# Optimization experiments

Hardware: AMD Instinct MI355X
Metric: run time of the kernel (lower is better)

## Reference

```python
"""One inference step (DEPTH layers) of a hybrid streaming encoder: parallel stick-breaking attention and HGRN2 branches merged by per-channel sigmoid gates, wrapped in a macaron pair of half-step SwiGLU FFNs, with 16 Hymba-style meta tokens prepended to every new stream.

Inputs:
  x_prompt      (BATCH, SEQ, D_MODEL)       first SEQ frames of BATCH new streams
  x_sample      (DEC_BATCH, DEC_SEQ, D_MODEL) next frames of DEC_BATCH running streams
  cache_sb_k/v  (DEPTH, DEC_BATCH, N_META + PAST_LEN, SB_HEADS, SB_HEAD_DIM) stick-breaking K/V rows: 16 pinned meta rows followed by the newest PAST_LEN frames
  state_hgrn    (DEPTH, DEC_BATCH, HG_HEADS, HG_HEAD_DIM, HG_HEAD_DIM) HGRN2 recurrent state
  + weights (see setup_inputs)
Returns the tuple
  (y_prompt       (BATCH, SEQ, D_MODEL),
   y_sample       (DEC_BATCH, DEC_SEQ, D_MODEL),
   prompt_sb_k    (DEPTH, BATCH, N_META + SEQ, SB_HEADS, SB_HEAD_DIM)   meta rows then frame rows,
   prompt_sb_v    (DEPTH, BATCH, N_META + SEQ, SB_HEADS, SB_HEAD_DIM),
   prompt_hgrn    (DEPTH, BATCH, HG_HEADS, HG_HEAD_DIM, HG_HEAD_DIM)  final state,
   sample_sb_k    (DEPTH, DEC_BATCH, DEC_SEQ, SB_HEADS, SB_HEAD_DIM)   new rows,
   sample_sb_v    (DEPTH, DEC_BATCH, DEC_SEQ, SB_HEADS, SB_HEAD_DIM),
   sample_hgrn    (DEPTH, DEC_BATCH, HG_HEADS, HG_HEAD_DIM, HG_HEAD_DIM) updated state)
"""
import jax, jax.numpy as jnp
from jax import lax
import numpy as np

D_MODEL = 1024
BATCH = 4
SEQ = 4096
DEPTH = 1
DEC_BATCH = 8
DEC_SEQ = 32
PAST_LEN = 2048

CHUNK = 64
N_META = 16
Q_BLOCK = 128
SB_HEADS = 8
SB_HEAD_DIM = 64
SB_WIDTH = SB_HEADS * SB_HEAD_DIM
HG_HEADS = 4
HG_HEAD_DIM = 128
HG_WIDTH = HG_HEADS * HG_HEAD_DIM
D_FF = 2816
EPS = 1e-6
IN_SPLITS = [SB_WIDTH, SB_WIDTH, SB_WIDTH, HG_WIDTH, HG_WIDTH, HG_WIDTH, HG_WIDTH, D_MODEL, D_MODEL]
N_IN = sum(IN_SPLITS)


def rmsnorm(x, g):
    xf = x.astype(jnp.float32)
    y = xf * lax.rsqrt(jnp.mean(xf * xf, axis=-1, keepdims=True) + EPS)
    return (y * g.astype(jnp.float32)).astype(x.dtype)


def half_ffn(x, g, w_gate, w_up, w_down):
    h = rmsnorm(x, g)
    return x + 0.5 * ((jax.nn.silu(h @ w_gate) * (h @ w_up)) @ w_down)


def sb_block(q, k, v, q_idx, k_idx):
    z = jnp.einsum('bqhd,bkhd->bhqk', q.astype(jnp.float32), k.astype(jnp.float32)) * (SB_HEAD_DIM ** -0.5)
    strict = k_idx[None, :] < q_idx[:, None]
    log_stay = jnp.where(strict, jax.nn.log_sigmoid(-z), 0.0)
    after = lax.cumsum(log_stay, axis=3, reverse=True) - log_stay
    a = jnp.where(strict, jnp.exp(jax.nn.log_sigmoid(z) + after), 0.0)
    return jnp.einsum('bhqk,bkhd->bqhd', a, v.astype(jnp.float32))


def sb_prompt(q, k, v):
    B, L, H, D = q.shape
    Lp = -(-L // Q_BLOCK) * Q_BLOCK
    pad = ((0, 0), (0, Lp - L), (0, 0), (0, 0))
    qp, kp, vp = jnp.pad(q, pad), jnp.pad(k, pad), jnp.pad(v, pad)
    n = Lp // Q_BLOCK
    qb = jnp.moveaxis(qp.reshape(B, n, Q_BLOCK, H, D), 1, 0)
    starts = jnp.arange(n, dtype=jnp.int32) * Q_BLOCK
    k_idx = jnp.arange(Lp, dtype=jnp.int32)
    out = lax.map(lambda a: sb_block(a[0], kp, vp, a[1] + jnp.arange(Q_BLOCK, dtype=jnp.int32), k_idx), (qb, starts))
    return jnp.moveaxis(out, 0, 1).reshape(B, Lp, H, D)[:, :L]


def hgrn_chunk(S, q, k, iv, logf):
    T = q.shape[1]
    b = jnp.cumsum(logf, axis=1)
    causal = jnp.arange(T)[:, None] >= jnp.arange(T)[None, :]
    diff = b[:, :, None] - b[:, None, :]
    decay = jnp.exp(jnp.where(causal[None, :, :, None, None], diff, -jnp.inf))
    scores = jnp.einsum('bthk,bshk,btshk->bhts', q, k, decay)
    o = jnp.einsum('bhts,bshv->bthv', scores, iv) + jnp.einsum('bthk,bhkv->bthv', q * jnp.exp(b), S)
    b_last = b[:, -1]
    S_new = jnp.exp(b_last)[..., None] * S + jnp.einsum('bshk,bshv->bhkv', k * jnp.exp(b_last[:, None] - b), iv)
    return o, S_new


def hgrn_prompt(q, k, iv, logf):
    B, L, H, K = q.shape
    V = iv.shape[-1]
    S0 = jnp.zeros((B, H, K, V), jnp.float32)
    o_meta, S = hgrn_chunk(S0, q[:, :N_META], k[:, :N_META], iv[:, :N_META], logf[:, :N_META])
    n = (L - N_META) // CHUNK
    blk = lambda a: jnp.moveaxis(a[:, N_META:].reshape(B, n, CHUNK, H, a.shape[-1]), 1, 0)

    def step(S, xs):
        o, S2 = hgrn_chunk(S, *xs)
        return S2, o

    S, outs = lax.scan(step, S, (blk(q), blk(k), blk(iv), blk(logf)))
    o_rest = jnp.moveaxis(outs, 0, 1).reshape(B, n * CHUNK, H, V)
    return jnp.concatenate([o_meta, o_rest], axis=1), S


def hgrn_lower_bounds(logits):
    p = jax.nn.softmax(logits.astype(jnp.float32), axis=0)
    return jnp.cumsum(p, axis=0) - p[0]


def setup_inputs(seed: int = 0) -> dict:
    key = jax.random.key(seed)
    ks = jax.random.split(key, 32)
    nrm = lambda k, s, sc: jax.random.normal(k, s, jnp.float32) * sc
    gain = lambda k, s: 1.0 + 0.02 * jax.random.normal(k, s, jnp.float32)
    L_cache = N_META + PAST_LEN
    return {
        'x_prompt': nrm(ks[0], (BATCH, SEQ, D_MODEL), 1.0),
        'x_sample': nrm(ks[1], (DEC_BATCH, DEC_SEQ, D_MODEL), 1.0),
        'cache_sb_k': nrm(ks[2], (DEPTH, DEC_BATCH, L_cache, SB_HEADS, SB_HEAD_DIM), 1.0),
        'cache_sb_v': nrm(ks[3], (DEPTH, DEC_BATCH, L_cache, SB_HEADS, SB_HEAD_DIM), 1.0),
        'state_hgrn': nrm(ks[4], (DEPTH, DEC_BATCH, HG_HEADS, HG_HEAD_DIM, HG_HEAD_DIM), 0.5),
        'meta_tokens': nrm(ks[5], (N_META, D_MODEL), 1.0),
        'ffn1_norm': gain(ks[6], (DEPTH, D_MODEL)),
        'ffn1_w_gate': nrm(ks[7], (DEPTH, D_MODEL, D_FF), D_MODEL ** -0.5),
        'ffn1_w_up': nrm(ks[8], (DEPTH, D_MODEL, D_FF), D_MODEL ** -0.5),
        'ffn1_w_down': nrm(ks[9], (DEPTH, D_FF, D_MODEL), D_FF ** -0.5),
        'mix_norm': gain(ks[10], (DEPTH, D_MODEL)),
        'w_in': nrm(ks[11], (DEPTH, D_MODEL, N_IN), D_MODEL ** -0.5),
        'b_gate': nrm(ks[12], (DEPTH, 2 * D_MODEL), 0.02),
        'hg_lb_logits': nrm(ks[13], (DEPTH + 1, HG_WIDTH), 0.1),
        'hg_out_norm': gain(ks[14], (DEPTH, HG_WIDTH)),
        'w_branch_a': nrm(ks[15], (DEPTH, SB_WIDTH, D_MODEL), SB_WIDTH ** -0.5),
        'w_branch_b': nrm(ks[16], (DEPTH, HG_WIDTH, D_MODEL), HG_WIDTH ** -0.5),
        'w_out': nrm(ks[17], (DEPTH, D_MODEL, D_MODEL), D_MODEL ** -0.5),
        'ffn2_norm': gain(ks[18], (DEPTH, D_MODEL)),
        'ffn2_w_gate': nrm(ks[19], (DEPTH, D_MODEL, D_FF), D_MODEL ** -0.5),
        'ffn2_w_up': nrm(ks[20], (DEPTH, D_MODEL, D_FF), D_MODEL ** -0.5),
        'ffn2_w_down': nrm(ks[21], (DEPTH, D_FF, D_MODEL), D_FF ** -0.5),
        'final_norm': gain(ks[22], (D_MODEL,)),
    }


def reference(x_prompt, x_sample, cache_sb_k, cache_sb_v, state_hgrn, meta_tokens,
              ffn1_norm, ffn1_w_gate, ffn1_w_up, ffn1_w_down, mix_norm, w_in, b_gate,
              hg_lb_logits, hg_out_norm, w_branch_a, w_branch_b, w_out,
              ffn2_norm, ffn2_w_gate, ffn2_w_up, ffn2_w_down, final_norm):
    lower = hgrn_lower_bounds(hg_lb_logits)
    split_at = np.cumsum(IN_SPLITS)[:-1].tolist()

    def pre_mix(x, l):
        x = half_ffn(x, ffn1_norm[l], ffn1_w_gate[l], ffn1_w_up[l], ffn1_w_down[l])
        h = rmsnorm(x, mix_norm[l])
        B, L, _ = h.shape
        qa, ka, va, zf, ih, qh, g, ga, gb = jnp.split(h @ w_in[l], split_at, axis=-1)
        heads_a = lambda a: a.reshape(B, L, SB_HEADS, SB_HEAD_DIM)
        heads_b = lambda a: a.astype(jnp.float32).reshape(B, L, HG_HEADS, HG_HEAD_DIM)
        lb = lower[l + 1]
        f = lb + (1.0 - lb) * jax.nn.sigmoid(zf.astype(jnp.float32))
        hg = (heads_b(qh), heads_b(1.0 - f), heads_b(ih), heads_b(jnp.log(f)))
        gates = jax.nn.sigmoid((jnp.concatenate([ga, gb], -1) + b_gate[l]).astype(jnp.float32))
        return x, (heads_a(qa), heads_a(ka), heads_a(va)), hg, g, gates

    def post_mix(x, l, oa, ob, g, gates):
        B, L, _ = x.shape
        on = ob * lax.rsqrt(jnp.mean(ob * ob, axis=-1, keepdims=True) + EPS) * hg_out_norm[l].astype(jnp.float32).reshape(HG_HEADS, HG_HEAD_DIM)
        ob = (on * jax.nn.silu(g.astype(jnp.float32).reshape(B, L, HG_HEADS, HG_HEAD_DIM))).reshape(B, L, HG_WIDTH).astype(x.dtype)
        oa = oa.reshape(B, L, SB_WIDTH).astype(x.dtype)
        gates = gates.astype(x.dtype)
        merged = gates[..., :D_MODEL] * (oa @ w_branch_a[l]) + gates[..., D_MODEL:] * (ob @ w_branch_b[l])
        x = x + merged @ w_out[l]
        return half_ffn(x, ffn2_norm[l], ffn2_w_gate[l], ffn2_w_up[l], ffn2_w_down[l])

    Bp = x_prompt.shape[0]
    xp = jnp.concatenate([jnp.broadcast_to(meta_tokens.astype(x_prompt.dtype)[None], (Bp, N_META, D_MODEL)), x_prompt], axis=1)
    pk, pv, ps = [], [], []
    for l in range(DEPTH):
        xp, (qa, ka, va), hg, g, gates = pre_mix(xp, l)
        oa = sb_prompt(qa, ka, va)
        ob, S = hgrn_prompt(*hg)
        xp = post_mix(xp, l, oa, ob, g, gates)
        pk.append(ka)
        pv.append(va)
        ps.append(S)
    y_prompt = rmsnorm(xp, final_norm)[:, N_META:]

    xs = x_sample
    T = xs.shape[1]
    Lc = cache_sb_k.shape[2]
    q_idx = Lc + jnp.arange(T, dtype=jnp.int32)
    k_idx = jnp.arange(Lc + T, dtype=jnp.int32)
    sk, sv, ss = [], [], []
    for l in range(DEPTH):
        xs, (qa, ka, va), hg, g, gates = pre_mix(xs, l)
        kk = jnp.concatenate([cache_sb_k[l], ka.astype(cache_sb_k.dtype)], axis=1)
        vv = jnp.concatenate([cache_sb_v[l], va.astype(cache_sb_v.dtype)], axis=1)
        oa = sb_block(qa, kk, vv, q_idx, k_idx)
        ob, S = hgrn_chunk(state_hgrn[l].astype(jnp.float32), *hg)
        xs = post_mix(xs, l, oa, ob, g, gates)
        sk.append(ka)
        sv.append(va)
        ss.append(S)
    y_sample = rmsnorm(xs, final_norm)

    return (y_prompt, y_sample, jnp.stack(pk), jnp.stack(pv), jnp.stack(ps), jnp.stack(sk), jnp.stack(sv), jnp.stack(ss))
```

## Files before the change

kernel.hip:

```cpp
#include <hip/hip_runtime.h>
#include <hip/hip_cooperative_groups.h>
#include <cstdio>
#include <cstdint>
namespace cg = cooperative_groups;
namespace pg8 {
#define PG8_LAS __attribute__((address_space(3)))
typedef unsigned short bf16_t;
typedef short bf16x8 __attribute__((ext_vector_type(8)));
typedef float f32x4 __attribute__((ext_vector_type(4)));
typedef unsigned u32x4 __attribute__((ext_vector_type(4)));
constexpr int BM = 256, BK = 64, HALF = 128, HTB = HALF * BK * 2  , STAGE_BYTES = 8 * HTB, NXCD = 8, WGM = 8;

__host__ __device__ __forceinline__ int lds_byte(int r, int c) { const int st = (r >> 4) * 2 + (c >> 5), rr = r & 15, cc = c & 31, ob = rr * 64 + cc * 2; return st * 1024 + (ob ^ (((ob >> 9) & 1) << 5)); }
__host__ __device__ __forceinline__ void stage_rc(int b, int& R, int& C) { const int st = b / 1024, sb = b % 1024, swz = sb ^ (((sb >> 9) & 1) << 5); R = (st >> 1) * 16 + swz / 64; C = (st & 1) * 32 + (swz % 64) / 2; }
__host__ __device__ __forceinline__ int perm32(int rho) { const int n = rho >> 4, i = rho & 15; return 8 * (i >> 2) + 4 * n + (i & 3); }

struct Unit { int pm, pn, kc; };
struct Gemm { const bf16_t* A; const bf16_t* Bt; int M, N, K; };

struct StaticOrder {
    int nM, nN, nwg, G, c;
    __host__ __device__ void init(int M, int N, int G_, int c_) { nM = M / BM; nN = N / BM; nwg = nM * nN; G = G_; c = c_; }
    __host__ __device__ bool next(int i, Unit& u) const {
        const long L = (long)i * G + c; if (L >= nwg) return false;
        int wgid = (int)L; { const int q = nwg / NXCD, r = nwg % NXCD, xcd = wgid % NXCD, off = wgid / NXCD; wgid = (xcd < r ? xcd * (q + 1) : r * (q + 1) + (xcd - r) * q) + off; }
        const int nig = WGM * nN, gid = wgid / nig, fm = gid * WGM, gsz = (nM - fm) < WGM ? (nM - fm) : WGM;
        u.pm = fm + ((wgid % nig) % gsz); u.pn = (wgid % nig) / gsz; u.kc = -1; return true;
    }
    __device__ __forceinline__ void a_ready(const Unit&) const {}
    __device__ __forceinline__ void done(const Unit&) const {}
};

__device__ __forceinline__ unsigned cvt_pk_bf16(float lo, float hi) { unsigned r; asm volatile("v_cvt_pk_bf16_f32 %0, %1, %2" : "=v"(r) : "v"(lo), "v"(hi)); return r; }
struct TailOrder {
    StaticOrder so; int nmini, nkc, G, c;
    __host__ __device__ void init(int Mmain, int N, int G_, int c_, int nextra, int nkc_) { so.init(Mmain, N, G_, c_); G = G_; c = c_; nkc = nkc_; nmini = nextra * so.nN * nkc_; }
    __host__ __device__ bool next(int i, Unit& u) const {
        const int cm = c < so.nwg ? (so.nwg - c + G - 1) / G : 0; if (i < cm) return so.next(i, u);
        const int j = (i - cm) * G + c; if (j >= nmini) return false;
        u.kc = j % nkc; u.pn = (j / nkc) % so.nN; u.pm = so.nM + j / (nkc * so.nN); return true; }
    __device__ __forceinline__ void a_ready(const Unit&) const {}
    __device__ __forceinline__ void done(const Unit&) const {}
};
template <class Epi, class Sched, bool ALIGN_EPI = false, bool SP2 = false>
__device__ __forceinline__ void gemm_phase(PG8_LAS unsigned char* lds, const Gemm g, const Sched S, const Epi E) {
    int tid_l = threadIdx.x; asm volatile("" : "+v"(tid_l)); const int tid = tid_l, wid = __builtin_amdgcn_readfirstlane(tid >> 6), lane = tid & 63, wr = wid >> 2, wc = wid & 3, fr = lane & 15, fq = lane >> 4;
    const int K = g.K, nt = K / BK;
    unsigned voffA[2], voffB[2];
#pragma unroll
    for (int i = 0; i < 2; ++i) { int R, C; stage_rc(tid * 16 + i * 8192, R, C); const int Rb = Epi::PERM ? ((R & ~31) + perm32(R & 31)) : R;
        voffA[i] = (unsigned)(R * K + C) * 2u; voffB[i] = (unsigned)(Rb * K + C) * 2u; }
    const size_t kstep = (size_t)(BK * 2);
    const size_t hstep = (size_t)HALF * K * 2;
    const size_t tstep = 2 * hstep;
    const unsigned ldsw = (unsigned)wid * 1024u;
    const int aoff = lds_byte(wr * 64 + fr, fq * 8), boff = lds_byte(wc * 32 + fr, fq * 8);
#define PG8_SA(b, h) (((b) * 2 + (h)) * HTB)
#define PG8_SB(b, h) ((4 + (b) * 2 + (h)) * HTB)
#define PG8_STAGE(bufoff, gbase, voff) do { _Pragma("unroll") for (int _i = 0; _i < 2; ++_i) \
        __builtin_amdgcn_global_load_lds((const unsigned*)((const char*)(gbase) + (voff)[_i]), (PG8_LAS unsigned*)(lds + (bufoff) + ldsw + _i * 8192), 16, 0, 0); } while (0)
#define PG8_LDA(dst, b, h) do { _Pragma("unroll") for (int m = 0; m < 4; ++m) _Pragma("unroll") for (int k = 0; k < 2; ++k) dst[m][k] = *(const PG8_LAS bf16x8*)(lds + PG8_SA(b, h) + aoff + m * 2048 + k * 1024); } while (0)
#define PG8_LDB(dst, b, h) do { _Pragma("unroll") for (int n = 0; n < 2; ++n) _Pragma("unroll") for (int k = 0; k < 2; ++k) dst[n][k] = *(const PG8_LAS bf16x8*)(lds + PG8_SB(b, h) + boff + n * 2048 + k * 1024); } while (0)
#define PG8_MMA(ai, bj, At, Bt) do { __builtin_amdgcn_s_setprio(1); _Pragma("unroll") for (int m = 0; m < 4; ++m) _Pragma("unroll") for (int n = 0; n < 2; ++n) _Pragma("unroll") for (int k = 0; k < 2; ++k) \
        acc[ai][bj][m][n] = __builtin_amdgcn_mfma_f32_16x16x32_bf16(Bt[n][k], At[m][k], acc[ai][bj][m][n], 0, 0, 0); __builtin_amdgcn_s_setprio(0); } while (0)
#define PG8_WAIT_V(n) asm volatile("s_waitcnt vmcnt(" #n ")" ::: "memory")
#define PG8_WAIT_L(n) asm volatile("s_waitcnt lgkmcnt(" #n ")" ::: "memory")
#define PG8_BAR __builtin_amdgcn_s_barrier()
#define PG8_SCHED __builtin_amdgcn_sched_barrier(0)
    Unit cur, nxt; nxt.pm = 0; nxt.pn = 0; nxt.kc = -1; int ui = 0;
    if (!S.next(0, cur)) return;
    f32x4 acc[2][2][4][2];
#pragma unroll
    for (int a = 0; a < 2; ++a)
#pragma unroll
        for (int b = 0; b < 2; ++b)
#pragma unroll
            for (int m = 0; m < 4; ++m)
#pragma unroll
                for (int n = 0; n < 2; ++n) acc[a][b][m][n] = (f32x4){0.f, 0.f, 0.f, 0.f};
    bf16x8 At[4][2], B0[2][2], B1[2][2];
    const char* cA = (const char*)g.A + (size_t)cur.pm * tstep + (cur.kc < 0 ? 0 : cur.kc * 512); const char* cB = (const char*)g.Bt + (size_t)cur.pn * tstep + (cur.kc < 0 ? 0 : cur.kc * 512);
    S.a_ready(cur);
    if constexpr (SP2) {
        PG8_STAGE(PG8_SB(0, 0), cB, voffB); PG8_STAGE(PG8_SB(0, 1), cB + hstep, voffB); PG8_STAGE(PG8_SA(0, 0), cA, voffA); PG8_STAGE(PG8_SA(0, 1), cA + hstep, voffA);
        if (wr == 1) PG8_BAR;
        PG8_WAIT_V(2); PG8_BAR;
        PG8_STAGE(PG8_SB(1, 0), cB + kstep, voffB); PG8_STAGE(PG8_SA(1, 0), cA + kstep, voffA); PG8_STAGE(PG8_SB(1, 1), cB + hstep + kstep, voffB);
        PG8_WAIT_V(6); PG8_BAR;
    } else {
        PG8_STAGE(PG8_SB(0, 0), cB, voffB); PG8_STAGE(PG8_SA(0, 0), cA, voffA); PG8_STAGE(PG8_SB(0, 1), cB + hstep, voffB); PG8_STAGE(PG8_SA(0, 1), cA + hstep, voffA);
        if (wr == 1) PG8_BAR;
        PG8_WAIT_V(4); PG8_BAR;
        PG8_STAGE(PG8_SB(1, 0), cB + kstep, voffB); PG8_STAGE(PG8_SA(1, 0), cA + kstep, voffA); PG8_STAGE(PG8_SB(1, 1), cB + hstep + kstep, voffB);
        PG8_WAIT_V(6); PG8_BAR;
    }
    for (;;) {
        const bool has_next = S.next(ui + 1, nxt);
        const int nk0 = nxt.kc < 0 ? 0 : nxt.kc * 512;
        const char* nA = has_next ? (const char*)g.A + (size_t)nxt.pm * tstep + nk0 : cA; const char* nB = has_next ? (const char*)g.Bt + (size_t)nxt.pn * tstep + nk0 : cB;
        const int unt = cur.kc < 0 ? nt : 4;
        for (int t = 0; t < unt; t += 2) {
            const bool last = (t == unt - 2);
            const char* a1 = cA + (size_t)(t + 1) * kstep;
            const char* a2 = last ? nA : cA + (size_t)(t + 2) * kstep; const char* b2 = last ? nB : cB + (size_t)(t + 2) * kstep;
            const char* a3 = a2 + kstep; const char* b3 = b2 + kstep;
            if (last && has_next) S.a_ready(nxt);
            if constexpr (SP2) {
            PG8_LDB(B0, 0, 0); PG8_LDB(B1, 0, 1); PG8_SCHED; PG8_LDA(At, 0, 0); PG8_STAGE(PG8_SA(1, 1), a1 + hstep, voffA);
            PG8_WAIT_V(8); PG8_WAIT_L(0); PG8_BAR; PG8_MMA(0, 0, At, B0); PG8_MMA(0, 1, At, B1); PG8_BAR; PG8_SCHED;
            PG8_LDA(At, 0, 1); PG8_STAGE(PG8_SB(0, 0), b2, voffB); PG8_STAGE(PG8_SB(0, 1), b2 + hstep, voffB); PG8_STAGE(PG8_SA(0, 0), a2, voffA);
            PG8_WAIT_V(8); PG8_WAIT_L(0); PG8_BAR; PG8_MMA(1, 0, At, B0); PG8_MMA(1, 1, At, B1); PG8_BAR; PG8_SCHED;
            PG8_LDB(B0, 1, 0); PG8_LDB(B1, 1, 1); PG8_SCHED; PG8_LDA(At, 1, 0); PG8_STAGE(PG8_SA(0, 1), a2 + hstep, voffA);
            PG8_WAIT_V(8); PG8_WAIT_L(0); PG8_BAR; PG8_MMA(0, 0, At, B0); PG8_MMA(0, 1, At, B1); PG8_BAR; PG8_SCHED;
            PG8_LDA(At, 1, 1); PG8_STAGE(PG8_SB(1, 0), b3, voffB); PG8_STAGE(PG8_SB(1, 1), b3 + hstep, voffB); PG8_STAGE(PG8_SA(1, 0), a3, voffA);
            PG8_WAIT_V(8); PG8_WAIT_L(0); PG8_BAR; PG8_MMA(1, 0, At, B0); PG8_MMA(1, 1, At, B1); PG8_BAR; PG8_SCHED;
            } else {
            PG8_LDB(B0, 0, 0); PG8_SCHED; PG8_LDA(At, 0, 0); PG8_STAGE(PG8_SA(1, 1), a1 + hstep, voffA);
            PG8_WAIT_L(8); PG8_BAR; PG8_WAIT_L(0); PG8_MMA(0, 0, At, B0); PG8_BAR; PG8_SCHED;
            PG8_LDB(B1, 0, 1); PG8_STAGE(PG8_SB(0, 0), b2, voffB);
            PG8_BAR; PG8_WAIT_L(0); PG8_MMA(0, 1, At, B1); PG8_BAR;
            PG8_LDA(At, 0, 1); PG8_STAGE(PG8_SA(0, 0), a2, voffA);
            PG8_BAR; PG8_WAIT_L(0); PG8_MMA(1, 0, At, B0); PG8_BAR; PG8_SCHED;
            PG8_STAGE(PG8_SB(0, 1), b2 + hstep, voffB);
            PG8_WAIT_V(6); PG8_BAR; PG8_MMA(1, 1, At, B1); PG8_BAR;
            PG8_LDB(B0, 1, 0); PG8_SCHED; PG8_LDA(At, 1, 0); PG8_STAGE(PG8_SA(0, 1), a2 + hstep, voffA);
            PG8_WAIT_L(8); PG8_BAR; PG8_WAIT_L(0); PG8_MMA(0, 0, At, B0); PG8_BAR; PG8_SCHED;
            PG8_LDB(B1, 1, 1); PG8_STAGE(PG8_SB(1, 0), b3, voffB);
            PG8_BAR; PG8_WAIT_L(0); PG8_MMA(0, 1, At, B1); PG8_BAR;
            PG8_LDA(At, 1, 1); PG8_STAGE(PG8_SA(1, 0), a3, voffA);
            PG8_BAR; PG8_WAIT_L(0); PG8_MMA(1, 0, At, B0); PG8_BAR; PG8_SCHED;
            PG8_STAGE(PG8_SB(1, 1), b3 + hstep, voffB);
            PG8_WAIT_V(6); PG8_BAR; PG8_MMA(1, 1, At, B1); PG8_BAR;
            }
        }
        if constexpr (ALIGN_EPI) { if (wr == 0) PG8_BAR; }
        if constexpr (!Epi::AFTER_DRAIN) { E(acc, cur, wr, wc, fr, fq); S.done(cur); }
        if (!has_next) break;
// ... 26 lines not shown
}

#define LAS __attribute__((address_space(3)))
typedef unsigned short bf16;
typedef float f32x4 __attribute__((ext_vector_type(4)));
typedef float f32x16 __attribute__((ext_vector_type(16)));
typedef short bf16x8 __attribute__((ext_vector_type(8)));
typedef unsigned u32x4 __attribute__((ext_vector_type(4)));
typedef unsigned u32x2 __attribute__((ext_vector_type(2)));
typedef float f32x2 __attribute__((ext_vector_type(2)));
using pg8::cvt_pk_bf16;

constexpr int NWAVES = 8, NTHREADS = 512;
constexpr int D = 1024, FF = 2816, NIN = 5632;
constexpr int MP = 16384;
constexpr int MS = 256;
constexpr int MO = MP + MS;
constexpr int MX = MO + 16;
constexpr int MPAD = 16896;
constexpr int LP = 4112;
constexpr int LC = 2064;
constexpr float EPS = 1e-6f;
constexpr float LOG2E = 1.4426950408889634f;
constexpr float QSCALE = 0.125f * LOG2E;
constexpr float SB_EXIT = 152.0f;

constexpr size_t O_YP = 0, O_YS = 16777216, O_PK = 17039360, O_PV = 25460736, O_PH = 33882112, O_SK = 34144256, O_SV = 34275328, O_SH = 34406400;
constexpr size_t WS_WGU1 = 0, WS_WD1 = 11534336, WS_WIN = 17301504, WS_WA = 28835840, WS_WB = 29884416, WS_WOUT = 30932992, WS_WGU2 = 33030144, WS_WD2 = 44564480;
constexpr size_t WS_SS = 50331648, SS_BYTES = (size_t)MPAD * 16 * 4;
constexpr size_t WS_XN = 54657024, WS_ACT = 89260032;
constexpr size_t WS_KKH = 184418304, WS_QB = 201719808, WS_QH = 219021312, WS_IVTP = 236322816, WS_IVTS = 253165568, WS_END = 253689856;
constexpr size_t WS_GA = WS_ACT, WS_GB = WS_ACT + 34603008, WS_SG = WS_ACT + 69206016;
constexpr int LDS_BYTES = 147456;
constexpr size_t WS_SLAB = 219021312;
constexpr size_t WS_CTL = 253689856, CTL_BYTES = 16384;
constexpr int LDS_BARST = 131072 + 64;

struct Args { const float* in[23]; float* out; unsigned char* ws; };
typedef const Args __attribute__((address_space(4)))* ArgsP;
__device__ __forceinline__ ArgsP argsp() { ArgsP p = (ArgsP)__builtin_amdgcn_kernarg_segment_ptr(); asm volatile("" : "+s"(p)); return p; }
enum { I_XP = 0, I_XS, I_CK, I_CV, I_ST, I_META, I_N1, I_WG1, I_WU1, I_WD1, I_NMIX, I_WIN, I_BG, I_LB, I_HGN, I_WA, I_WB, I_WOUT, I_N2, I_WG2, I_WU2, I_WD2, I_NF };

__device__ __forceinline__ float wave_sum(float v) {
#pragma unroll
    for (int o = 1; o < 64; o <<= 1) v += __shfl_xor(v, o);
    return v;
}
__device__ __forceinline__ float ex2(float x) { return __builtin_amdgcn_exp2f(x); }
__device__ __forceinline__ float lg2(float x) { return __builtin_amdgcn_logf(x); }
__device__ __forceinline__ float sigmoidf_(float x) { return 1.0f / (1.0f + ex2(-x * LOG2E)); }
__device__ __forceinline__ float rstd_from_ss(const float* ss, int r) {
    const f32x4* p = (const f32x4*)(ss + (size_t)r * 16);
    f32x4 a = p[0], b = p[1], c = p[2], d = p[3];
    float s = ((a.x + a.y) + (a.z + a.w)) + ((b.x + b.y) + (b.z + b.w)) + ((c.x + c.y) + (c.z + c.w)) + ((d.x + d.y) + (d.z + d.w));
    return rsqrtf(s * (1.0f / 1024.0f) + EPS);
}
__device__ __forceinline__ const float* xin_row(ArgsP A, int r) {
    if (r < MP) return A->in[I_XP] + (size_t)r * D;
    if (r < MO) return A->in[I_XS] + (size_t)(r - MP) * D;
    if (r < MX) return A->in[I_META] + (size_t)(r - MO) * D;
    return nullptr;
}

__device__ __forceinline__ void p0_transpose_item(const float* W, int K, int N, bf16* WT, int il, LAS float* scr, int item, int lane) {
    const int nblk = N / 32, kb = item / nblk, nb = item % nblk, k0 = 64 * kb, n0 = 32 * nb;
#pragma unroll 8
// ... 27 lines not shown
            if (r < I_BR) { p0_transpose_item(A->in[I_WB], 512, D, (bf16*)(ws + WS_WB), 0, scr, r, lane); continue; } r -= I_BR;
            if (r < I_OU) { p0_transpose_item(A->in[I_WOUT], D, D, (bf16*)(ws + WS_WOUT), 0, scr, r, lane); continue; } r -= I_OU;
            if (r < I_GU) { p0_transpose_item(A->in[I_WG2], D, FF, (bf16*)(ws + WS_WGU2), 1, scr, r, lane); continue; } r -= I_GU;
            if (r < I_GU) { p0_transpose_item(A->in[I_WU2], D, FF, (bf16*)(ws + WS_WGU2), 2, scr, r, lane); continue; } r -= I_GU;
            p0_transpose_item(A->in[I_WD2], FF, D, (bf16*)(ws + WS_WD2), 0, scr, r, lane);
        }
    }
}
__device__ __forceinline__ void p0_phase(ArgsP A, LAS unsigned char* lds, int wave, int lane) {
    const int G = gridDim.x, gw = blockIdx.x * NWAVES + wave, NGW = G * NWAVES;
    unsigned char* ws = A->ws;
    p0_weights(A, lds, wave, lane, gw, NGW, false);
    bf16* XN = (bf16*)(ws + WS_XN); float* SS0 = (float*)(ws + WS_SS);
    const f32x4* g1 = (const f32x4*)A->in[I_N1] + lane;
    for (int m = gw; m < MPAD; m += NGW) {
        const float* xr = xin_row(A, m);
        unsigned long long* o8 = (unsigned long long*)(XN + (size_t)m * D) + lane;
        float s = 0.f;
        if (xr) {
            const f32x4* x4 = (const f32x4*)xr + lane;
#pragma unroll
            for (int j = 0; j < 4; ++j) { f32x4 v = x4[64 * j]; const f32x4 g = g1[64 * j]; s += (v.x * v.x + v.y * v.y) + (v.z * v.z + v.w * v.w);
                o8[64 * j] = (unsigned long long)cvt_pk_bf16(v.x * g.x, v.y * g.y) | ((unsigned long long)cvt_pk_bf16(v.z * g.z, v.w * g.w) << 32); }
        } else {
#pragma unroll
            for (int j = 0; j < 4; ++j) o8[64 * j] = 0ull;
        }
        s = wave_sum(s);
        if (lane < 16) SS0[(size_t)m * 16 + lane] = lane == 0 ? s : 0.f;
    }
}

struct EpiSwiGLU {
    static constexpr bool PERM = true, AFTER_DRAIN = false;
    bf16* act; const float* ss;
    __device__ __forceinline__ void operator()(const f32x4 (&acc)[2][2][4][2], const pg8::Unit& u, int wr, int wc, int fr, int fq) const {
        const int col0 = u.pn * 128 + wc * 32 + 8 * fq;
#pragma unroll
        for (int ai = 0; ai < 2; ++ai)
#pragma unroll
            for (int m = 0; m < 4; ++m) {
                const int r = u.pm * 256 + ai * 128 + wr * 64 + m * 16 + fr;
                const float rs = rstd_from_ss(ss, r);
                float o[8];
#pragma unroll
                for (int n = 0; n < 2; ++n)
#pragma unroll
                    for (int e = 0; e < 4; ++e) { const float g = acc[ai][0][m][n][e] * rs, up = acc[ai][1][m][n][e] * rs; o[4 * n + e] = g * up / (1.0f + ex2(-g * LOG2E)); }
                u32x4 w; w.x = cvt_pk_bf16(o[0], o[1]); w.y = cvt_pk_bf16(o[2], o[3]); w.z = cvt_pk_bf16(o[4], o[5]); w.w = cvt_pk_bf16(o[6], o[7]);
                *(u32x4*)(act + (size_t)r * FF + col0) = w;
            }
    }
};
template <int SRC_INPUTS, int HALF_SCALE, int HAS_XN> struct EpiResid {
    static constexpr bool PERM = false, AFTER_DRAIN = false;
    const float* xp; const float* xs; const float* xm; float* X; bf16* XN; const float* gnext; float* ss; float* slab; int ntile, pm0;
    __device__ __forceinline__ void operator()(const f32x4 (&acc)[2][2][4][2], const pg8::Unit& u, int wr, int wc, int fr, int fq) const {
        const int col0 = u.pn * 256 + wc * 32 + 4 * fq;
        if (u.kc >= 0) {
            float* sl = slab + ((size_t)(u.kc * ntile + (u.pm - pm0)) * 256) * 1024;
#pragma unroll
            for (int ai = 0; ai < 2; ++ai)
#pragma unroll
                for (int m = 0; m < 4; ++m)
#pragma unroll
                    for (int bj = 0; bj < 2; ++bj)
#pragma unroll
                        for (int n = 0; n < 2; ++n) *(f32x4*)(sl + (size_t)(ai * 128 + wr * 64 + m * 16 + fr) * 1024 + col0 + bj * 128 + n * 16) = acc[ai][bj][m][n];
            return;
        }
#pragma unroll
        for (int ai = 0; ai < 2; ++ai)
#pragma unroll
            for (int m = 0; m < 4; ++m) {
                const int r = u.pm * 256 + ai * 128 + wr * 64 + m * 16 + fr;
                const float* srow = SRC_INPUTS ? (r < MP ? xp + (size_t)r * D : (r < MO ? xs + (size_t)(r - MP) * D : (r < MX ? xm + (size_t)(r - MO) * D : nullptr))) : (X + (size_t)r * D);
                float s = 0.f;
#pragma unroll
                for (int bj = 0; bj < 2; ++bj)
#pragma unroll
                    for (int n = 0; n < 2; ++n) {
                        const int c = col0 + bj * 128 + n * 16;
                        f32x4 v = acc[ai][bj][m][n] * (HALF_SCALE ? 0.5f : 1.0f);
                        if (srow) v += *(const f32x4*)(srow + c);
                        s += (v.x * v.x + v.y * v.y) + (v.z * v.z + v.w * v.w);
                        if (r < MO) *(f32x4*)(X + (size_t)r * D + c) = v;
                        if (HAS_XN) { const f32x4 g = *(const f32x4*)(gnext + c); u32x2 w; w.x = cvt_pk_bf16(v.x * g.x, v.y * g.y); w.y = cvt_pk_bf16(v.z * g.z, v.w * g.w); *(u32x2*)(XN + (size_t)r * D + c) = w; }
                    }
                s += __shfl_xor(s, 16); s += __shfl_xor(s, 32);
                if (fq == 0) ss[(size_t)r * 16 + u.pn * 4 + wc] = s;
            }
    }
};
template <int SRC_INPUTS, int HALF_SCALE, int HAS_XN> __device__ __forceinline__ void resid_finish(const float* xp, const float* xs, const float* xm, float* X, bf16* XN, const float* gnext, float* ss,
                                                                                                   const float* slab, int nkc, int ntile, int nrows, int gw, int ngw, int lane) {
    for (int rr = gw; rr < nrows; rr += ngw) { const int r = MP + rr;
        const float* srow = SRC_INPUTS ? (r < MO ? xs + (size_t)(r - MP) * D : xm + (size_t)(r - MO) * D) : (X + (size_t)r * D);
        float s = 0.f;
#pragma unroll
        for (int j = 0; j < 4; ++j) { const int c = 4 * lane + 256 * j; f32x4 a = {0.f, 0.f, 0.f, 0.f};
            for (int kc = 0; kc < nkc; ++kc) a += *(const f32x4*)(slab + ((size_t)kc * ntile * 256 + rr) * 1024 + c);
            f32x4 v = a * (HALF_SCALE ? 0.5f : 1.0f) + *(const f32x4*)(srow + c);
            s += (v.x * v.x + v.y * v.y) + (v.z * v.z + v.w * v.w);
            if (r < MO) *(f32x4*)(X + (size_t)r * D + c) = v;
            if (HAS_XN) { const f32x4 g = *(const f32x4*)(gnext + c); u32x2 w; w.x = cvt_pk_bf16(v.x * g.x, v.y * g.y); w.y = cvt_pk_bf16(v.z * g.z, v.w * g.w); *(u32x2*)(XN + (size_t)r * D + c) = w; } }
        s = wave_sum(s);
        if (lane < 16) ss[(size_t)r * 16 + lane] = lane == 0 ? s : 0.f; }
}
struct EpiWin {
    static constexpr bool PERM = false, AFTER_DRAIN = false;
    unsigned char* ws; float* out; const float* lbp; const float* bgp; const float* ss;
    template <int TYPE> __device__ __forceinline__ void run(const f32x4 (&acc)[2][2][4][2], const pg8::Unit& u, int wr, int wc, int fr, int fq, int cbase) const {
        const int col0 = u.pn * 256 + wc * 32 + 4 * fq - cbase;
#pragma unroll
        for (int ai = 0; ai < 2; ++ai)
#pragma unroll
            for (int m = 0; m < 4; ++m) {
                const int r = u.pm * 256 + ai * 128 + wr * 64 + m * 16 + fr;
                const int rlim = (TYPE == 0 || TYPE >= 6) ? MO : MX;
                if (r < rlim) {
                const float rs = rstd_from_ss(ss, r);
#pragma unroll
                for (int bj = 0; bj < 2; ++bj)
#pragma unroll
                    for (int n = 0; n < 2; ++n) {
                        const int cc = col0 + bj * 128 + n * 16;
                        const f32x4 v = acc[ai][bj][m][n] * rs;
                        if (TYPE == 0) {
                            u32x2 w; w.x = cvt_pk_bf16(v.x * QSCALE, v.y * QSCALE); w.y = cvt_pk_bf16(v.z * QSCALE, v.w * QSCALE); *(u32x2*)((bf16*)(ws + WS_QB) + (size_t)r * 512 + cc) = w;
                        } else if (TYPE == 1 || TYPE == 2) {
                            const size_t ob = TYPE == 2 ? O_PV : O_PK, os = TYPE == 2 ? O_SV : O_SK;
                            if (r < MP) { const int b = r >> 12, t = r & 4095; *(f32x4*)(out + ob + ((size_t)(b * LP + 16 + t)) * 512 + cc) = v; }
                            else if (r < MO) { *(f32x4*)(out + os + (size_t)(r - MP) * 512 + cc) = v; }
                            else { const int mm = r - MO;
#pragma unroll
                                for (int b = 0; b < 4; ++b) *(f32x4*)(out + ob + ((size_t)(b * LP + mm)) * 512 + cc) = v; }
                        } else if (TYPE == 3) {
                            const f32x4 l0 = *(const f32x4*)(lbp + cc), l1 = *(const f32x4*)(lbp + 512 + cc);
                            _Float16 h[4];
#pragma unroll
                            for (int e = 0; e < 4; ++e) { const float oml = 1.0f / (1.0f + ex2((l1[e] - l0[e]) * LOG2E));
                                h[e] = (_Float16)(oml / (1.0f + ex2(v[e] * LOG2E))); }
                            u32x2 w; w.x = (unsigned)__builtin_bit_cast(unsigned short, h[0]) | ((unsigned)__builtin_bit_cast(unsigned short, h[1]) << 16);
// ... 9 lines not shown
#pragma unroll
                                for (int b = 0; b < 4; ++b) { bf16* p = (bf16*)(ws + WS_IVTP) + ((size_t)((b * 4 + h) * 128 + vv)) * LP + mm; p[0] = e0; p[LP] = e1; p[2 * LP] = e2; p[3 * LP] = e3; } }
                        } else if (TYPE == 5) {
                            u32x2 w; w.x = cvt_pk_bf16(v.x, v.y); w.y = cvt_pk_bf16(v.z, v.w); *(u32x2*)((bf16*)(ws + WS_QH) + (size_t)r * 512 + cc) = w;
                        } else if (TYPE == 6) {
                            float o[4];
#pragma unroll
                            for (int e = 0; e < 4; ++e) o[e] = v[e] / (1.0f + ex2(-v[e] * LOG2E));
                            u32x2 w; w.x = cvt_pk_bf16(o[0], o[1]); w.y = cvt_pk_bf16(o[2], o[3]); *(u32x2*)((bf16*)(ws + WS_SG) + (size_t)r * 512 + cc) = w;
                        } else {
                            const f32x4 bg = *(const f32x4*)(bgp + (TYPE == 8 ? 1024 : 0) + cc); float o[4];
#pragma unroll
                            for (int e = 0; e < 4; ++e) o[e] = 1.0f / (1.0f + ex2(-(v[e] + bg[e]) * LOG2E));
                            u32x2 w; w.x = cvt_pk_bf16(o[0], o[1]); w.y = cvt_pk_bf16(o[2], o[3]); *(u32x2*)((bf16*)(ws + (TYPE == 8 ? WS_GB : WS_GA)) + (size_t)r * D + cc) = w;
                        }
                    }
                }
            }
    }
    __device__ __forceinline__ void operator()(const f32x4 (&acc)[2][2][4][2], const pg8::Unit& u, int wr, int wc, int fr, int fq) const {
        const int pn = u.pn;
        if (pn < 2) run<0>(acc, u, wr, wc, fr, fq, 0);
        else if (pn < 4) run<1>(acc, u, wr, wc, fr, fq, 512);
        else if (pn < 6) run<2>(acc, u, wr, wc, fr, fq, 1024);
        else if (pn < 8) run<3>(acc, u, wr, wc, fr, fq, 1536);
        else if (pn < 10) run<4>(acc, u, wr, wc, fr, fq, 2048);
        else if (pn < 12) run<5>(acc, u, wr, wc, fr, fq, 2560);
        else if (pn < 14) run<6>(acc, u, wr, wc, fr, fq, 3072);
        else if (pn < 18) run<7>(acc, u, wr, wc, fr, fq, 3584);
        else run<8>(acc, u, wr, wc, fr, fq, 4608);
    }
};
__device__ __forceinline__ float bf2f(unsigned short h) { return __builtin_bit_cast(float, (unsigned)h << 16); }
template <int PASS> struct EpiMerge {
    static constexpr bool PERM = false, AFTER_DRAIN = false;
    bf16* ga; const bf16* gb;
    __device__ __forceinline__ void operator()(const f32x4 (&acc)[2][2][4][2], const pg8::Unit& u, int wr, int wc, int fr, int fq) const {
        const int col0 = u.pn * 256 + wc * 32 + 4 * fq;
#pragma unroll
        for (int ai = 0; ai < 2; ++ai)
#pragma unroll
            for (int m = 0; m < 4; ++m) {
                const int r = u.pm * 256 + ai * 128 + wr * 64 + m * 16 + fr;
#pragma unroll
                for (int bj = 0; bj < 2; ++bj)
#pragma unroll
                    for (int n = 0; n < 2; ++n) {
                        const int c = col0 + bj * 128 + n * 16;
                        const f32x4 v = acc[ai][bj][m][n];
                        u32x2* pa = (u32x2*)(ga + (size_t)r * D + c);
                        const u32x2 wa = *pa;
                        const float a0 = bf2f(wa.x & 0xffffu), a1 = bf2f(wa.x >> 16), a2 = bf2f(wa.y & 0xffffu), a3 = bf2f(wa.y >> 16);
                        float o0, o1, o2, o3;
                        if (PASS == 0) { o0 = a0 * v.x; o1 = a1 * v.y; o2 = a2 * v.z; o3 = a3 * v.w; }
                        else { const u32x2 wb = *(const u32x2*)(gb + (size_t)r * D + c);
                            o0 = a0 + bf2f(wb.x & 0xffffu) * v.x; o1 = a1 + bf2f(wb.x >> 16) * v.y; o2 = a2 + bf2f(wb.y & 0xffffu) * v.z; o3 = a3 + bf2f(wb.y >> 16) * v.w; }
                        u32x2 w; w.x = cvt_pk_bf16(o0, o1); w.y = cvt_pk_bf16(o2, o3); *pa = w;
                    }
            }
    }
};

__device__ __forceinline__ bf16x8 pack8(const float* f) { u32x4 w; w.x = cvt_pk_bf16(f[0], f[1]); w.y = cvt_pk_bf16(f[2], f[3]); w.z = cvt_pk_bf16(f[4], f[5]); w.w = cvt_pk_bf16(f[6], f[7]); return __builtin_bit_cast(bf16x8, w); }
template <bool WRITE> __device__ __forceinline__ void attn_item(ArgsP A, int item, int lane) {
    const float* kdiag; const float* vdiag; const float* klow; const float* vlow; int qrow0, posq0, nblk, h;
    if (item < 4096) { const int b = item >> 10; h = (item >> 7) & 7; const int qt = item & 127;
        qrow0 = b * 4096 + 32 * qt; posq0 = 16 + 32 * qt; nblk = qt + 2;
        klow = A->out + O_PK + (size_t)b * LP * 512 + h * 64; vlow = A->out + O_PV + (size_t)b * LP * 512 + h * 64;
        kdiag = klow + (size_t)posq0 * 512; vdiag = vlow + (size_t)posq0 * 512;
    } else { const int id = item - 4096, s = id >> 3; h = id & 7;
        qrow0 = MP + 32 * s; posq0 = LC; nblk = 66;
        klow = A->in[I_CK] + (size_t)s * LC * 512 + h * 64; vlow = A->in[I_CV] + (size_t)s * LC * 512 + h * 64;
        kdiag = A->out + O_SK + (size_t)s * 32 * 512 + h * 64; vdiag = A->out + O_SV + (size_t)s * 32 * 512 + h * 64;
    }
    bf16* qo = (bf16*)(A->ws + WS_QB) + (size_t)qrow0 * 512 + h * 64;
    const int ql = lane & 31, hi = lane >> 5;
    bf16x8 qf[4];
#pragma unroll
    for (int s = 0; s < 4; ++s) qf[s] = *(const bf16x8*)(qo + (size_t)ql * 512 + 16 * s + 8 * hi);
    const int rA = (ql & 3) + 4 * (ql >> 3), hA = (ql >> 2) & 1, kappaA = 8 * hA + rA + (rA >= 8 ? 8 : 0);
    f32x16 o0, o1;
#pragma unroll
    for (int r = 0; r < 16; ++r) { o0[r] = 0.f; o1[r] = 0.f; }
    float R = 0.f;
    for (int j = 0; j < nblk; ++j) {
        const int pos0 = posq0 - 32 * j;
        const float* kb = j == 0 ? kdiag : klow; const float* vb = j == 0 ? vdiag : vlow;
        const int rb = j == 0 ? 0 : pos0;
        int rowA = rb + kappaA; rowA = rowA < 0 ? 0 : rowA;
        const float* kp = kb + (size_t)rowA * 512 + 8 * hi;
        f32x16 sacc;
// ... 340 lines not shown
#define REP_P3 1
#endif
#ifndef REP_P34
#define REP_P34 1
#endif
    for (int rep34 = 0; rep34 < REP_P34; ++rep34) {
    for (int rep3 = 0; rep3 < REP_P3; ++rep3) {
    { ArgsP A = argsp(); unsigned char* ws = A->ws; pg8::Gemm g{(const bf16*)(ws + WS_XN), (const bf16*)(ws + WS_WIN), MPAD, NIN, D}; pg8::StaticOrder S; S.init(MPAD, NIN, GX, BX); EpiWin E{ws, A->out, A->in[I_LB], A->in[I_BG], SSP(A, 1)};
      pg8::gemm_phase<EpiWin, pg8::StaticOrder, true, true>(lds, g, S, E); }
    GRID_SYNC();
    }
#ifdef REP_PREP
    { const int tid = TIDL; for (int it = BX; it < NPREP; it += GX) hgrn_prep<false>(argsp(), lds, it, tid); }
#endif
    { const int tid = TIDL; for (int it = BX; it < NPREP; it += GX) hgrn_prep<true>(argsp(), lds, it, tid); }
    GRID_SYNC();
    {
        const int G = GX, bx = BX; const int tid = TIDL;
        const int abase = G > 48 ? 48 : 0, na = G - abase;
#ifdef REP_SCAN
        for (int it = bx; it < 48; it += G) hgrn_scan<false>(argsp(), lds, it, tid);
#endif
        for (int it = bx; it < 48; it += G) hgrn_scan<true>(argsp(), lds, it, tid);
#ifdef REP_ATT
        if (bx >= abase) for (int it = (bx - abase) * NWAVES + WAVE; it < 4160; it += na * NWAVES) attn_item<false>(argsp(), it, LANE);
#endif
        if (bx >= abase) { for (int it = (bx - abase) * NWAVES + WAVE; it < 4160; it += na * NWAVES) attn_item<true>(argsp(), it, LANE);
            p0_weights(argsp(), lds, WAVE, LANE, (bx - abase) * NWAVES + WAVE, na * NWAVES, true); }
    }
    GRID_SYNC();
    { const int tid = TIDL; hgrn_finalize(argsp(), BX * NWAVES + WAVE, GX * NWAVES, LANE); }
    GRID_SYNC();
    }
    { ArgsP A = argsp(); unsigned char* ws = A->ws; pg8::Gemm g{(const bf16*)(ws + WS_QB), (const bf16*)(ws + WS_WA), MO, D, 512}; pg8::StaticOrder S; S.init(MO, D, GX, BX); EpiMerge<0> E{(bf16*)(ws + WS_GA), (const bf16*)(ws + WS_GB)};
      pg8::gemm_phase<EpiMerge<0>, pg8::StaticOrder, true, true>(lds, g, S, E); }
    __threadfence(); __syncthreads();
    { ArgsP A = argsp(); unsigned char* ws = A->ws; pg8::Gemm g{(const bf16*)(ws + WS_SG), (const bf16*)(ws + WS_WB), MO, D, 512}; pg8::StaticOrder S; S.init(MO, D, GX, BX); EpiMerge<1> E{(bf16*)(ws + WS_GA), (const bf16*)(ws + WS_GB)};
      pg8::gemm_phase<EpiMerge<1>, pg8::StaticOrder, true, true>(lds, g, S, E); }
    GRID_SYNC();
    { ArgsP A = argsp(); unsigned char* ws = A->ws; pg8::Gemm g{(const bf16*)(ws + WS_GA), (const bf16*)(ws + WS_WOUT), MO, D, D}; pg8::StaticOrder S; S.init(MO, D, GX, BX);
      EpiResid<0, 0, 1> E{nullptr, nullptr, nullptr, A->out, (bf16*)(ws + WS_XN), A->in[I_N2], SSP(A, 2), nullptr, 0, 0};
      pg8::gemm_phase<EpiResid<0, 0, 1>, pg8::StaticOrder, true, true>(lds, g, S, E); }
    GRID_SYNC();
#ifndef REP_P7
#define REP_P7 1
#endif
    for (int rep = 0; rep < REP_P7; ++rep) {
    { ArgsP A = argsp(); unsigned char* ws = A->ws; pg8::Gemm g{(const bf16*)(ws + WS_XN), (const bf16*)(ws + WS_WGU2), MO, 2 * FF, D}; pg8::StaticOrder S; S.init(MO, 2 * FF, GX, BX); EpiSwiGLU E{(bf16*)(ws + WS_ACT), SSP(A, 2)};
      pg8::gemm_phase<EpiSwiGLU, pg8::StaticOrder, true, true>(lds, g, S, E); }
    GRID_SYNC();
    }
    { ArgsP A = argsp(); unsigned char* ws = A->ws; pg8::Gemm g{(const bf16*)(ws + WS_ACT), (const bf16*)(ws + WS_WD2), MO, D, FF}; pg8::TailOrder S; S.init(MP, D, GX, BX, 1, 11);
      EpiResid<0, 1, 0> E{nullptr, nullptr, nullptr, A->out, nullptr, nullptr, SSP(A, 3), (float*)(ws + WS_SLAB), 1, 64};
      pg8::gemm_phase<EpiResid<0, 1, 0>, pg8::TailOrder, true, true>(lds, g, S, E); }
    GRID_SYNC();
    { const int tid = TIDL; ArgsP A = argsp(); unsigned char* ws = A->ws;
      resid_finish<0, 1, 0>(nullptr, nullptr, nullptr, A->out, nullptr, nullptr, SSP(A, 3), (const float*)(ws + WS_SLAB), 11, 1, 256, BX * NWAVES + WAVE, GX * NWAVES, LANE); }
    GRID_SYNC();
    {
        const int tid = TIDL; ArgsP A = argsp(); float* X = A->out; const float* SS3 = SSP(A, 3);
        const int gw = BX * NWAVES + WAVE, NGW = GX * NWAVES; const f32x4* gf = (const f32x4*)A->in[I_NF] + LANE;
        for (int m = gw; m < MO; m += NGW) { const float rs = rstd_from_ss(SS3, m); f32x4* x4 = (f32x4*)(X + (size_t)m * D) + LANE;
#pragma unroll
            for (int j = 0; j < 4; ++j) { f32x4 v = x4[64 * j]; const f32x4 gg = gf[64 * j]; x4[64 * j] = v * rs * gg; } }
    }
}

extern "C" void kernel_launch(void* const* d_in, const int* in_sizes, int n_in, void* d_out, int out_size, void* d_ws, size_t ws_size, hipStream_t stream) {
    static int grid = 0;
    if (grid == 0) {
        if (n_in != 23 || ws_size < WS_CTL + CTL_BYTES || out_size != 34930688) { fprintf(stderr, "kernel_launch: unexpected problem shape (n_in %d, out %d, ws %zu)\n", n_in, out_size, ws_size); grid = -1; return; }
        int dev = 0, cus = 0, per_cu = 0;
        hipGetDevice(&dev); hipDeviceGetAttribute(&cus, hipDeviceAttributeMultiprocessorCount, dev);
// ... 16 lines not shown
```

Before: 1.476 ms.

## Fuse gated merge of two projection GEMMs into one K-concatenated GEMM

Replaces two back-to-back GEMM passes, each with a read-modify-write merge epilogue, with a single GEMM over concatenated K. Partway through the K loop a mid-hook rescales the accumulator by ga/gb. The final epilogue multiplies by gb and writes to a separate merged buffer. This removes one full pass over the gate buffer and one GEMM phase's prologue and epilogue. The cost is a reciprocal of the gate, which is numerically risky near zero, and global loads inside the main loop.

```diff
diff --git a/kernel.hip b/kernel.hip
--- a/kernel.hip
+++ b/kernel.hip
@@ -16,7 +16,7 @@
 __host__ __device__ __forceinline__ int perm32(int rho) { const int n = rho >> 4, i = rho & 15; return 8 * (i >> 2) + 4 * n + (i & 3); }
 
 struct Unit { int pm, pn, kc; };
-struct Gemm { const bf16_t* A; const bf16_t* Bt; int M, N, K; };
+struct Gemm { const bf16_t* A; const bf16_t* Bt; int M, N, K; long adelta, bdelta; int ksplit, ntk; };
 
 struct StaticOrder {
     int nM, nN, nwg, G, c;
@@ -45,7 +45,7 @@
 template <class Epi, class Sched, bool ALIGN_EPI = false, bool SP2 = false>
 __device__ __forceinline__ void gemm_phase(PG8_LAS unsigned char* lds, const Gemm g, const Sched S, const Epi E) {
     int tid_l = threadIdx.x; asm volatile("" : "+v"(tid_l)); const int tid = tid_l, wid = __builtin_amdgcn_readfirstlane(tid >> 6), lane = tid & 63, wr = wid >> 2, wc = wid & 3, fr = lane & 15, fq = lane >> 4;
-    const int K = g.K, nt = K / BK;
+    const int K = g.K, nt = g.ntk ? g.ntk : K / BK, ks = g.ksplit ? g.ksplit : 0x7fffffff;
     unsigned voffA[2], voffB[2];
 #pragma unroll
     for (int i = 0; i < 2; ++i) { int R, C; stage_rc(tid * 16 + i * 8192, R, C); const int Rb = Epi::PERM ? ((R & ~31) + perm32(R & 31)) : R;
@@ -101,8 +101,9 @@
         const int unt = cur.kc < 0 ? nt : 4;
         for (int t = 0; t < unt; t += 2) {
             const bool last = (t == unt - 2);
-            const char* a1 = cA + (size_t)(t + 1) * kstep;
-            const char* a2 = last ? nA : cA + (size_t)(t + 2) * kstep; const char* b2 = last ? nB : cB + (size_t)(t + 2) * kstep;
+            if constexpr (Epi::HAS_MID) { if (t == ks) E.mid(acc, cur, wr, wc, fr, fq); }
+            const char* a1 = cA + (size_t)(t + 1) * kstep + (t + 1 >= ks ? g.adelta : 0);
+            const char* a2 = last ? nA : cA + (size_t)(t + 2) * kstep + (t + 2 >= ks ? g.adelta : 0); const char* b2 = last ? nB : cB + (size_t)(t + 2) * kstep + (t + 2 >= ks ? g.bdelta : 0);
             const char* a3 = a2 + kstep; const char* b3 = b2 + kstep;
             if (last && has_next) S.a_ready(nxt);
             if constexpr (SP2) {
@@ -195,6 +196,7 @@
 constexpr size_t WS_KKH = 184418304, WS_QB = 201719808, WS_QH = 219021312, WS_IVTP = 236322816, WS_IVTS = 253165568, WS_END = 253689856;
 constexpr size_t WS_GA = WS_ACT, WS_GB = WS_ACT + 34603008, WS_SG = WS_ACT + 69206016;
 constexpr int LDS_BYTES = 147456;
+constexpr size_t WS_MRG = 219021312;
 constexpr size_t WS_SLAB = 219021312;
 constexpr size_t WS_CTL = 253689856, CTL_BYTES = 16384;
 constexpr int LDS_BARST = 131072 + 64;
@@ -288,7 +290,7 @@
 }
 
 struct EpiSwiGLU {
-    static constexpr bool PERM = true, AFTER_DRAIN = false;
+    static constexpr bool PERM = true, AFTER_DRAIN = false, HAS_MID = false;
     bf16* act; const float* ss;
     __device__ __forceinline__ void operator()(const f32x4 (&acc)[2][2][4][2], const pg8::Unit& u, int wr, int wc, int fr, int fq) const {
         const int col0 = u.pn * 128 + wc * 32 + 8 * fq;
@@ -309,7 +311,7 @@
     }
 };
 template <int SRC_INPUTS, int HALF_SCALE, int HAS_XN> struct EpiResid {
-    static constexpr bool PERM = false, AFTER_DRAIN = false;
+    static constexpr bool PERM = false, AFTER_DRAIN = false, HAS_MID = false;
     const float* xp; const float* xs; const float* xm; float* X; bf16* XN; const float* gnext; float* ss; float* slab; int ntile, pm0;
     __device__ __forceinline__ void operator()(const f32x4 (&acc)[2][2][4][2], const pg8::Unit& u, int wr, int wc, int fr, int fq) const {
         const int col0 = u.pn * 256 + wc * 32 + 4 * fq;
@@ -364,7 +366,7 @@
         if (lane < 16) ss[(size_t)r * 16 + lane] = lane == 0 ? s : 0.f; }
 }
 struct EpiWin {
-    static constexpr bool PERM = false, AFTER_DRAIN = false;
+    static constexpr bool PERM = false, AFTER_DRAIN = false, HAS_MID = false;
     unsigned char* ws; float* out; const float* lbp; const float* bgp; const float* ss;
     template <int TYPE> __device__ __forceinline__ void run(const f32x4 (&acc)[2][2][4][2], const pg8::Unit& u, int wr, int wc, int fr, int fq, int cbase) const {
         const int col0 = u.pn * 256 + wc * 32 + 4 * fq - cbase;
@@ -440,31 +442,46 @@
     }
 };
 __device__ __forceinline__ float bf2f(unsigned short h) { return __builtin_bit_cast(float, (unsigned)h << 16); }
-template <int PASS> struct EpiMerge {
-    static constexpr bool PERM = false, AFTER_DRAIN = false;
-    bf16* ga; const bf16* gb;
+__device__ __forceinline__ float bf2f(unsigned h) { return __builtin_bit_cast(float, h << 16); }
+struct EpiMergeF {
+    static constexpr bool PERM = false, AFTER_DRAIN = false, HAS_MID = true;
+    const bf16* ga; const bf16* gb; bf16* merged;
+    __device__ __forceinline__ void mid(f32x4 (&acc)[2][2][4][2], const pg8::Unit& u, int wr, int wc, int fr_in, int fq_in) const {
+        int fr = fr_in, fq = fq_in; asm volatile("" : "+v"(fr), "+v"(fq));
+        const int col0 = u.pn * 256 + wc * 32 + 4 * fq;
+#pragma unroll
+        for (int ai = 0; ai < 2; ++ai)
+#pragma unroll
+            for (int m = 0; m < 4; ++m) {
+                const size_t ro = (size_t)(u.pm * 256 + ai * 128 + wr * 64 + m * 16 + fr) * D + col0;
+#pragma unroll
+                for (int bj = 0; bj < 2; ++bj) { u32x2 wa[2], wb[2];
+#pragma unroll
+                    for (int n = 0; n < 2; ++n) { wa[n] = *(const u32x2*)(ga + ro + bj * 128 + n * 16); wb[n] = *(const u32x2*)(gb + ro + bj * 128 + n * 16); }
+#pragma unroll
+                    for (int n = 0; n < 2; ++n) { f32x4& v = acc[ai][bj][m][n]; const u32x2 a = wa[n], b = wb[n];
+                        v.x *= bf2f(a.x & 0xffffu) * __builtin_amdgcn_rcpf(bf2f(b.x & 0xffffu)); v.y *= bf2f(a.x >> 16) * __builtin_amdgcn_rcpf(bf2f(b.x >> 16));
+                        v.z *= bf2f(a.y & 0xffffu) * __builtin_amdgcn_rcpf(bf2f(b.y & 0xffffu)); v.w *= bf2f(a.y >> 16) * __builtin_amdgcn_rcpf(bf2f(b.y >> 16)); } }
+            }
+    }
     __device__ __forceinline__ void operator()(const f32x4 (&acc)[2][2][4][2], const pg8::Unit& u, int wr, int wc, int fr, int fq) const {
         const int col0 = u.pn * 256 + wc * 32 + 4 * fq;
 #pragma unroll
         for (int ai = 0; ai < 2; ++ai)
 #pragma unroll
             for (int m = 0; m < 4; ++m) {
-                const int r = u.pm * 256 + ai * 128 + wr * 64 + m * 16 + fr;
+                const size_t ro = (size_t)(u.pm * 256 + ai * 128 + wr * 64 + m * 16 + fr) * D + col0;
+                u32x2 wb[2][2];
 #pragma unroll
                 for (int bj = 0; bj < 2; ++bj)
 #pragma unroll
-                    for (int n = 0; n < 2; ++n) {
-                        const int c = col0 + bj * 128 + n * 16;
-                        const f32x4 v = acc[ai][bj][m][n];
-                        u32x2* pa = (u32x2*)(ga + (size_t)r * D + c);
-                        const u32x2 wa = *pa;
-                        const float a0 = bf2f(wa.x & 0xffffu), a1 = bf2f(wa.x >> 16), a2 = bf2f(wa.y & 0xffffu), a3 = bf2f(wa.y >> 16);
-                        float o0, o1, o2, o3;
-                        if (PASS == 0) { o0 = a0 * v.x; o1 = a1 * v.y; o2 = a2 * v.z; o3 = a3 * v.w; }
-                        else { const u32x2 wb = *(const u32x2*)(gb + (size_t)r * D + c);
-                            o0 = a0 + bf2f(wb.x & 0xffffu) * v.x; o1 = a1 + bf2f(wb.x >> 16) * v.y; o2 = a2 + bf2f(wb.y & 0xffffu) * v.z; o3 = a3 + bf2f(wb.y >> 16) * v.w; }
-                        u32x2 w; w.x = cvt_pk_bf16(o0, o1); w.y = cvt_pk_bf16(o2, o3); *pa = w;
-                    }
+                    for (int n = 0; n < 2; ++n) wb[bj][n] = *(const u32x2*)(gb + ro + bj * 128 + n * 16);
+#pragma unroll
+                for (int bj = 0; bj < 2; ++bj)
+#pragma unroll
+                    for (int n = 0; n < 2; ++n) { const f32x4 v = acc[ai][bj][m][n]; const u32x2 b = wb[bj][n];
+                        u32x2 w; w.x = cvt_pk_bf16(v.x * bf2f(b.x & 0xffffu), v.y * bf2f(b.x >> 16)); w.y = cvt_pk_bf16(v.z * bf2f(b.y & 0xffffu), v.w * bf2f(b.y >> 16));
+                        *(u32x2*)(merged + ro + bj * 128 + n * 16) = w; }
             }
     }
 };
@@ -871,13 +888,12 @@
     { const int tid = TIDL; hgrn_finalize(argsp(), BX * NWAVES + WAVE, GX * NWAVES, LANE); }
     GRID_SYNC();
     }
-    { ArgsP A = argsp(); unsigned char* ws = A->ws; pg8::Gemm g{(const bf16*)(ws + WS_QB), (const bf16*)(ws + WS_WA), MO, D, 512}; pg8::StaticOrder S; S.init(MO, D, GX, BX); EpiMerge<0> E{(bf16*)(ws + WS_GA), (const bf16*)(ws + WS_GB)};
-      pg8::gemm_phase<EpiMerge<0>, pg8::StaticOrder, true, true>(lds, g, S, E); }
-    __threadfence(); __syncthreads();
-    { ArgsP A = argsp(); unsigned char* ws = A->ws; pg8::Gemm g{(const bf16*)(ws + WS_SG), (const bf16*)(ws + WS_WB), MO, D, 512}; pg8::StaticOrder S; S.init(MO, D, GX, BX); EpiMerge<1> E{(bf16*)(ws + WS_GA), (const bf16*)(ws + WS_GB)};
-      pg8::gemm_phase<EpiMerge<1>, pg8::StaticOrder, true, true>(lds, g, S, E); }
-    GRID_SYNC();
-    { ArgsP A = argsp(); unsigned char* ws = A->ws; pg8::Gemm g{(const bf16*)(ws + WS_GA), (const bf16*)(ws + WS_WOUT), MO, D, D}; pg8::StaticOrder S; S.init(MO, D, GX, BX);
+    { ArgsP A = argsp(); unsigned char* ws = A->ws; const long kst8 = 8 * 128;
+      pg8::Gemm g{(const bf16*)(ws + WS_QB), (const bf16*)(ws + WS_WA), MO, D, 512, (long)WS_SG - (long)WS_QB - kst8, (long)WS_WB - (long)WS_WA - kst8, 8, 16};
+      pg8::StaticOrder S; S.init(MO, D, GX, BX); EpiMergeF E{(const bf16*)(ws + WS_GA), (const bf16*)(ws + WS_GB), (bf16*)(ws + WS_MRG)};
+      pg8::gemm_phase<EpiMergeF, pg8::StaticOrder, true, true>(lds, g, S, E); }
+    GRID_SYNC();
+    { ArgsP A = argsp(); unsigned char* ws = A->ws; pg8::Gemm g{(const bf16*)(ws + WS_MRG), (const bf16*)(ws + WS_WOUT), MO, D, D}; pg8::StaticOrder S; S.init(MO, D, GX, BX);
       EpiResid<0, 0, 1> E{nullptr, nullptr, nullptr, A->out, (bf16*)(ws + WS_XN), A->in[I_N2], SSP(A, 2), nullptr, 0, 0};
       pg8::gemm_phase<EpiResid<0, 0, 1>, pg8::StaticOrder, true, true>(lds, g, S, E); }
     GRID_SYNC();
```

New measurement: 1.397 ms. 5.4% less time.
